# Optimization experiments

Hardware: AMD Instinct MI355X
Metric: run time of the kernel (lower is better)

Reference implementation:

```python
import math
import jax, jax.numpy as jnp
from jax import lax

D_MODEL = 1024
BATCH = 32
SEQ = 2048
DEPTH = 4

HEAD_DIM = 64
QBLOCK = 128
A_HEADS = 8
A_KV = 2
A_WINDOW = 128
B_HEADS = 8
B_KV = 2
CMP_BLOCK = 32
CMP_STRIDE = 16
CMP_HIDDEN = 128
SEL_BLOCK = 64
SEL_TOPN = 16
B_WINDOW = 512
SEL_QCHUNK = 16
C_HEADS = 8
BRANCH_WIDTH = 512
N_BRANCH = 3
REL_BUCKETS = 32
REL_MAX_DIST = 128
D_FF = 2816
FFN_RES = 0.5
N_SUB = 3
EPS = 1e-6
IN_WIDTH = (A_HEADS + 2 * A_KV) * HEAD_DIM + (B_HEADS + 6 * B_KV) * HEAD_DIM + 3 * B_HEADS + 3 * C_HEADS * HEAD_DIM + N_BRANCH * D_MODEL


def in_layout():
    widths = [
        ("a_q", A_HEADS * HEAD_DIM), ("a_k", A_KV * HEAD_DIM), ("a_v", A_KV * HEAD_DIM),
        ("b_q", B_HEADS * HEAD_DIM),
        ("b_k_cmp", B_KV * HEAD_DIM), ("b_v_cmp", B_KV * HEAD_DIM),
        ("b_k_slc", B_KV * HEAD_DIM), ("b_v_slc", B_KV * HEAD_DIM),
        ("b_k_win", B_KV * HEAD_DIM), ("b_v_win", B_KV * HEAD_DIM),
        ("b_gate", 3 * B_HEADS),
        ("c_q", C_HEADS * HEAD_DIM), ("c_k", C_HEADS * HEAD_DIM), ("c_v", C_HEADS * HEAD_DIM),
        ("merge_gate", N_BRANCH * D_MODEL),
    ]
    out, off = {}, 0
    for name, w in widths:
        out[name] = (off, off + w)
        off += w
    return out


def rms_norm(x, gain):
    x32 = x.astype(jnp.float32)
    y = x32 * lax.rsqrt(jnp.mean(x32 * x32, axis=-1, keepdims=True) + EPS)
    return (y * gain.astype(jnp.float32)).astype(x.dtype)


def swiglu(h, w_gate, w_up, w_down):
    return (jax.nn.silu(h @ w_gate) * (h @ w_up)) @ w_down


def t5_bucket(dist):
    max_exact = REL_BUCKETS // 2
    d = jnp.maximum(dist, 0)
    ratio = jnp.log(jnp.maximum(d, 1).astype(jnp.float32) / max_exact) / math.log(REL_MAX_DIST / max_exact)
    large = jnp.minimum(max_exact + (ratio * (REL_BUCKETS - max_exact)).astype(jnp.int32), REL_BUCKETS - 1)
    return jnp.where(d < max_exact, d, large)


def masked_softmax(logits, mask):
    logits = jnp.where(mask, logits.astype(jnp.float32), -1e30)
    m = jnp.max(logits, axis=-1, keepdims=True)
    e = jnp.where(mask, jnp.exp(logits - m), 0.0)
    s = jnp.sum(e, axis=-1, keepdims=True)
    return e / jnp.where(s > 0, s, 1.0)


def band_bias(table, window):
    dist = window + jnp.arange(QBLOCK)[:, None] - jnp.arange(window + QBLOCK)[None, :]
    return jnp.moveaxis(table[t5_bucket(dist)], -1, 0).astype(jnp.float32)


def banded_attention(q, k, v, bias, window, sink):
    bsz, g, hpg, s, dh = q.shape
    nblk = s // QBLOCK
    span = window + QBLOCK
    kp = jnp.pad(k, ((0, 0), (0, 0), (window, 0), (0, 0)))
    vp = jnp.pad(v, ((0, 0), (0, 0), (window, 0), (0, 0)))
    qb = jnp.moveaxis(q.reshape(bsz, g, hpg, nblk, QBLOCK, dh), 3, 0)
    iq = jnp.arange(QBLOCK)[:, None]
    jk = jnp.arange(span)[None, :]
    dist = window + iq - jk
    in_band = (dist >= 0) & (dist < window)
    scale = 1.0 / math.sqrt(dh)

    def block(args):
        qi, blk = args
        start = blk * QBLOCK
        kb = lax.dynamic_slice_in_dim(kp, start, span, axis=2)
        vb = lax.dynamic_slice_in_dim(vp, start, span, axis=2)
        mask = in_band & (start - window + jk >= 0)
        logits = jnp.einsum('bghqd,bgkd->bghqk', qi, kb).astype(jnp.float32) * scale + bias
        logits = jnp.where(mask, logits, -1e30)
        if sink is None:
            p = jax.nn.softmax(logits, axis=-1)
        else:
            sk = sink.astype(jnp.float32)[None, :, :, None, None]
            m = jnp.maximum(jnp.max(logits, axis=-1, keepdims=True), sk)
            e = jnp.exp(logits - m)
            p = e / (jnp.sum(e, axis=-1, keepdims=True) + jnp.exp(sk - m))
        return jnp.einsum('bghqk,bgkd->bghqd', p.astype(vb.dtype), vb)

    out = lax.map(block, (qb, jnp.arange(nblk)))
    return jnp.moveaxis(out, 0, 3).reshape(bsz, g, hpg, s, dh)


def swa_sink_attention(q, k, v, sinks, rel_table_a):
    bsz, s, _ = q.shape
    hpg = A_HEADS // A_KV
    qh = q.reshape(bsz, s, A_KV, hpg, HEAD_DIM).transpose(0, 2, 3, 1, 4)
    kh = k.reshape(bsz, s, A_KV, HEAD_DIM).transpose(0, 2, 1, 3)
    vh = v.reshape(bsz, s, A_KV, HEAD_DIM).transpose(0, 2, 1, 3)
    bias = band_bias(rel_table_a, A_WINDOW).reshape(A_KV, hpg, QBLOCK, A_WINDOW + QBLOCK)
    o = banded_attention(qh, kh, vh, bias, A_WINDOW, sinks.reshape(A_KV, hpg))
    return o.transpose(0, 3, 1, 2, 4).reshape(bsz, s, A_HEADS * HEAD_DIM)


def nsa_compress(kv, pos, w1, w2):
    bsz, s, _ = kv.shape
    ncmp = (s - CMP_BLOCK) // CMP_STRIDE + 1
    kv_r = kv.reshape(bsz, s, B_KV, HEAD_DIM)
    idx = jnp.arange(ncmp)[:, None] * CMP_STRIDE + jnp.arange(CMP_BLOCK)[None, :]
    blocks = kv_r[:, idx] + pos[None, None, :, None, :]
    flat = blocks.transpose(0, 3, 1, 2, 4).reshape(bsz, B_KV, ncmp, CMP_BLOCK * HEAD_DIM)
    return jax.nn.gelu(flat @ w1) @ w2


def nsa_selected_attention(qh, k_slc, v_slc, sel_idx, rel_table_b):
    bsz, g, hpg, s, dh = qh.shape
    nsel = s // SEL_BLOCK
    n_top = sel_idx.shape[-1]
    nk = n_top * SEL_BLOCK
    nchunk = s // SEL_QCHUNK
    kb = k_slc.reshape(bsz, nsel, SEL_BLOCK, g, dh).transpose(0, 3, 1, 2, 4)
    vb = v_slc.reshape(bsz, nsel, SEL_BLOCK, g, dh).transpose(0, 3, 1, 2, 4)
    qc = jnp.moveaxis(qh.reshape(bsz, g, hpg, nchunk, SEL_QCHUNK, dh), 3, 0)
    ic = jnp.moveaxis(sel_idx.reshape(bsz, g, nchunk, SEL_QCHUNK, n_top), 2, 0)
    tc = jnp.arange(s).reshape(nchunk, SEL_QCHUNK)
    table = rel_table_b.reshape(REL_BUCKETS, g, hpg).transpose(1, 0, 2)
    gidx = jnp.arange(g)[None, :, None, None]
    gather = jax.vmap(jax.vmap(lambda blocks, ix: blocks[ix]))
    scale = 1.0 / math.sqrt(dh)

    def chunk(args):
        qi, ii, ti = args
        kg = gather(kb, ii).reshape(bsz, g, SEL_QCHUNK, nk, dh)
        vg = gather(vb, ii).reshape(bsz, g, SEL_QCHUNK, nk, dh)
        kpos = (ii[..., None] * SEL_BLOCK + jnp.arange(SEL_BLOCK)).reshape(bsz, g, SEL_QCHUNK, nk)
        dist = ti[None, None, :, None] - kpos
        bias = jnp.moveaxis(table[gidx, t5_bucket(dist)], -1, 2)
        logits = jnp.einsum('bghqd,bgqkd->bghqk', qi, kg).astype(jnp.float32) * scale + bias
        p = masked_softmax(logits, (dist >= 0)[:, :, None])
        return jnp.einsum('bghqk,bgqkd->bghqd', p.astype(vg.dtype), vg)

    out = lax.map(chunk, (qc, ic, tc))
    return jnp.moveaxis(out, 0, 3).reshape(bsz, g, hpg, s, dh)


def nsa_attention(q, k_cmp, v_cmp, k_slc, v_slc, k_win, v_win, gate_logits, cmp_pos, cmp_w1, cmp_w2, rel_table_b):
    bsz, s, _ = q.shape
    g, hpg = B_KV, B_HEADS // B_KV
    qh = q.reshape(bsz, s, g, hpg, HEAD_DIM).transpose(0, 2, 3, 1, 4)
    t = jnp.arange(s)
    scale = 1.0 / math.sqrt(HEAD_DIM)
    kc = nsa_compress(k_cmp, cmp_pos[0], cmp_w1[0], cmp_w2[0])
    vc = nsa_compress(v_cmp, cmp_pos[1], cmp_w1[1], cmp_w2[1])
    ncmp = kc.shape[2]
    cstart = jnp.arange(ncmp) * CMP_STRIDE
    cmp_mask = (cstart + CMP_BLOCK - 1)[None, :] <= t[:, None]
    logits_c = jnp.einsum('bghsd,bgnd->bghsn', qh, kc).astype(jnp.float32) * scale
    p_cmp = masked_softmax(logits_c, cmp_mask)
    o_cmp = jnp.einsum('bghsn,bgnd->bghsd', p_cmp.astype(vc.dtype), vc)
    nsel = s // SEL_BLOCK
    sstart = jnp.arange(nsel) * SEL_BLOCK
    overlap = ((cstart[:, None] < sstart[None, :] + SEL_BLOCK) & (cstart[:, None] + CMP_BLOCK > sstart[None, :])).astype(jnp.float32)
    imp = jnp.einsum('bgsn,nj->bgsj', jnp.sum(p_cmp, axis=2), overlap)
    cur = t // SEL_BLOCK
    jsel = jnp.arange(nsel)[None, :]
    forced = (jsel == 0) | (jsel == cur[:, None]) | (jsel == cur[:, None] - 1)
    future = sstart[None, :] > t[:, None]
    prio = jnp.where(forced, jnp.inf, jnp.where(future, -jnp.inf, imp))
    _, sel_idx = lax.top_k(prio, min(SEL_TOPN, nsel))
    o_slc = nsa_selected_attention(qh, k_slc, v_slc, sel_idx, rel_table_b)
    kw = k_win.reshape(bsz, s, g, HEAD_DIM).transpose(0, 2, 1, 3)
    vw = v_win.reshape(bsz, s, g, HEAD_DIM).transpose(0, 2, 1, 3)
    bias_w = band_bias(rel_table_b, B_WINDOW).reshape(g, hpg, QBLOCK, B_WINDOW + QBLOCK)
    o_win = banded_attention(qh, kw, vw, bias_w, B_WINDOW, None)
    gates = jax.nn.sigmoid(gate_logits.astype(jnp.float32)).reshape(bsz, s, 3, g, hpg).transpose(2, 0, 3, 4, 1)[..., None]
    gates = gates.astype(q.dtype)
    o = gates[0] * o_cmp + gates[1] * o_slc + gates[2] * o_win
    return o.transpose(0, 3, 1, 2, 4).reshape(bsz, s, B_HEADS * HEAD_DIM)


def stick_breaking_attention(q, k, v):
    bsz, s, _ = q.shape
    qh = q.reshape(bsz, s, C_HEADS, HEAD_DIM).transpose(0, 2, 1, 3)
    kh = k.reshape(bsz, s, C_HEADS, HEAD_DIM).transpose(0, 2, 1, 3)
    vh = v.reshape(bsz, s, C_HEADS, HEAD_DIM).transpose(0, 2, 1, 3)
    scale = 1.0 / math.sqrt(HEAD_DIM)
    outs = []
    for blk in range(s // QBLOCK):
        s0, s1 = blk * QBLOCK, (blk + 1) * QBLOCK
        z = jnp.einsum('bhqd,bhkd->bhqk', qh[:, :, s0:s1], kh[:, :, :s1]).astype(jnp.float32) * scale
        strict = jnp.arange(s1)[None, :] < jnp.arange(s0, s1)[:, None]
        log_keep = jnp.where(strict, jax.nn.log_sigmoid(-z), 0.0)
        later = lax.cumsum(log_keep, axis=3, reverse=True) - log_keep
        w = jnp.where(strict, jnp.exp(jax.nn.log_sigmoid(z) + later), 0.0)
        outs.append(jnp.einsum('bhqk,bhkd->bhqd', w.astype(vh.dtype), vh[:, :, :s1]))
    o = jnp.concatenate(outs, axis=2)
    return o.transpose(0, 2, 1, 3).reshape(bsz, s, C_HEADS * HEAD_DIM)


def token_mixing(u, w_in, sinks, cmp_pos, cmp_w1, cmp_w2, w_branch, w_out, rel_bias):
    lay = in_layout()

    def proj(name):
        a, b = lay[name]
        return u @ w_in[:, a:b]

    y_a = swa_sink_attention(proj("a_q"), proj("a_k"), proj("a_v"), sinks, rel_bias[:, :A_HEADS])
    y_b = nsa_attention(proj("b_q"), proj("b_k_cmp"), proj("b_v_cmp"), proj("b_k_slc"), proj("b_v_slc"),
                        proj("b_k_win"), proj("b_v_win"), proj("b_gate"), cmp_pos, cmp_w1, cmp_w2,
                        rel_bias[:, A_HEADS:A_HEADS + B_HEADS])
    y_c = stick_breaking_attention(proj("c_q"), proj("c_k"), proj("c_v"))
    bsz, s, _ = u.shape
    gates = jax.nn.sigmoid(proj("merge_gate")).reshape(bsz, s, N_BRANCH, D_MODEL)
    merged = (gates[:, :, 0] * (y_a @ w_branch[0]) + gates[:, :, 1] * (y_b @ w_branch[1])
              + gates[:, :, 2] * (y_c @ w_branch[2]))
    return merged @ w_out


# ... rest of the reference not shown
```

## Files before the change

kernel.hip:

```cpp
#include <hip/hip_runtime.h>
#include <hip/hip_cooperative_groups.h>
#include <cstdio>
#include <cstdint>
namespace cg = cooperative_groups;

#ifndef MK_PER_PHASE_LAUNCH
#define MK_PER_PHASE_LAUNCH 0
#endif

#ifndef PHMASK
#define PHMASK 0xFFFF
#endif
#define PHON(k) ((PHMASK >> (k)) & 1)
#ifndef REPMASK
#define REPMASK 0
#endif
#define NREP(k) (1 + ((REPMASK >> (k)) & 1))
#define LAS __attribute__((address_space(3)))
typedef unsigned short bf16_t;
typedef short bf16x8 __attribute__((ext_vector_type(8)));
typedef float f32x4 __attribute__((ext_vector_type(4)));
typedef float f32x2 __attribute__((ext_vector_type(2)));
typedef unsigned u32x4 __attribute__((ext_vector_type(4)));
typedef unsigned u32x2 __attribute__((ext_vector_type(2)));
// ... 497 lines not shown
                float mx = -1e30f;
#pragma unroll
                for (int nt = 0; nt < 4; ++nt)
#pragma unroll
                    for (int j = 0; j < 4; ++j) { const int dist = dbase - (16 * nt + j); const bool valid = (unsigned)dist < (unsigned)W;
                        const unsigned di = (unsigned)dist < 127u ? (unsigned)dist : 127u;
                        const float lg = valid ? (s[qt][nt][j] * C1 + lut[di]) : -1e30f; s[qt][nt][j] = lg; mx = fmaxf(mx, lg); }
                mx = fmaxf(mx, __shfl_xor(mx, 16)); mx = fmaxf(mx, __shfl_xor(mx, 32));
                mnew = fmaxf(mrun[qt], mx); alpha = __builtin_amdgcn_exp2f(mrun[qt] - mnew);
#pragma unroll
                for (int nt = 0; nt < 4; ++nt)
#pragma unroll
                    for (int j = 0; j < 4; ++j) s[qt][nt][j] = __builtin_amdgcn_exp2f(s[qt][nt][j] - mnew);
            }
            float ps = 0.f;
#pragma unroll
            for (int nt = 0; nt < 4; ++nt) ps += (s[qt][nt][0] + s[qt][nt][1]) + (s[qt][nt][2] + s[qt][nt][3]);
            lrun[qt] = lrun[qt] * alpha + ps;
            if (__any(mnew > mrun[qt])) {
#pragma unroll
                for (int dt = 0; dt < 4; ++dt) o[qt][dt] = o[qt][dt] * alpha; }
            mrun[qt] = mnew;
        }
        bf16x8 pb[2][2];
#pragma unroll
        for (int qt = 0; qt < 2; ++qt)
#pragma unroll
            for (int p = 0; p < 2; ++p) { u32x4 w; w.x = cvtpk(s[qt][2 * p][0], s[qt][2 * p][1]); w.y = cvtpk(s[qt][2 * p][2], s[qt][2 * p][3]);
                w.z = cvtpk(s[qt][2 * p + 1][0], s[qt][2 * p + 1][1]); w.w = cvtpk(s[qt][2 * p + 1][2], s[qt][2 * p + 1][3]); pb[qt][p] = __builtin_bit_cast(bf16x8, w); }
#pragma unroll
        for (int dt = 0; dt < 4; ++dt)
#pragma unroll
            for (int p = 0; p < 2; ++p) {
#pragma unroll
                for (int qt = 0; qt < 2; ++qt) o[qt][dt] = MFMA16(vfr[dt][p], pb[qt][p], o[qt][dt]); }
        }
        LDS_BARRIER();
        kb = kbn; kbn = kbnn; buf ^= 1;
    }
#pragma unroll
    for (int qt = 0; qt < 2; ++qt) { float l = lrun[qt]; l += __shfl_xor(l, 16); l += __shfl_xor(l, 32);
        const float inv = 1.f / l;
#pragma unroll
        for (int dt = 0; dt < 4; ++dt) o[qt][dt] = o[qt][dt] * inv; }
}

constexpr int AW_VT = 0, AW_LUT = 8 * ATT_TILE;
template <int MODE>
__device__ __forceinline__ void attn_wave(LAS unsigned char* lds, const bf16_t* qkv, bf16_t* Yout, const float* sinks, int wi) {
    int tid_ = threadIdx.x; asm volatile("" : "+v"(tid_));
    const int lane = tid_ & 63, wid = __builtin_amdgcn_readfirstlane(tid_ >> 6), c = lane & 15, g = lane >> 4;
    constexpr float LOG2E = 1.4426950408889634f, C1 = 0.125f * LOG2E;
    constexpr int NQT = 4;
    const int qb = wi & 31, h = (wi >> 5) & 7, b = wi >> 8; const int q0 = qb * 64;
    const bf16_t* base = qkv + (size_t)b * SEQ * QP;
    const bf16_t* qp = base + (MODE == MODE_A ? C_AQ + h * 64 : C_CQ + h * 64);
    const bf16_t* kp = base + (MODE == MODE_A ? C_AK + (h >> 2) * 64 : C_CK + h * 64);
    const bf16_t* vp = base + (MODE == MODE_A ? C_AV + (h >> 2) * 64 : C_CV + h * 64);
    LAS unsigned char* Vs = lds + AW_VT + wid * ATT_TILE;
    const LAS float* lutp = (const LAS float*)(lds + AW_LUT) + h * 128;
    bf16x8 qf[NQT][2];
#pragma unroll
    for (int qt = 0; qt < NQT; ++qt)
#pragma unroll
        for (int ks = 0; ks < 2; ++ks) qf[qt][ks] = *(const bf16x8*)(qp + (size_t)(q0 + qt * 16 + c) * QP + ks * 32 + g * 8);
    f32x4 o[NQT][4];
#pragma unroll
    for (int qt = 0; qt < NQT; ++qt)
#pragma unroll
        for (int dt = 0; dt < 4; ++dt) o[qt][dt] = (f32x4){0.f, 0.f, 0.f, 0.f};
    float mrun[NQT], lrun[NQT], carry[NQT];
#pragma unroll
    for (int qt = 0; qt < NQT; ++qt) { mrun[qt] = -1e30f; lrun[qt] = 0.f; carry[qt] = 0.f; }
    const int kb_hi = (q0 + 63) >> 5;
    int kb_lo = 0;
    if (MODE == MODE_A) { const int lo = q0 - 127; kb_lo = lo > 0 ? (lo >> 5) : 0; }
    for (int kb = kb_hi; kb >= kb_lo; --kb) {
        const int k0 = kb * 32;
        u32x4 vr[4];
#pragma unroll
        for (int i = 0; i < 4; ++i) { const int e = lane + 64 * i; vr[i] = *(const u32x4*)(vp + (size_t)(k0 + (e >> 3)) * QP + (e & 7) * 8); }
        bf16x8 kf[2][2];
#pragma unroll
        for (int nt = 0; nt < 2; ++nt)
#pragma unroll
            for (int ks = 0; ks < 2; ++ks) kf[nt][ks] = *(const bf16x8*)(kp + (size_t)(k0 + 16 * nt + c) * QP + ks * 32 + g * 8);
#pragma unroll
        for (int i = 0; i < 4; ++i) { const int e = lane + 64 * i; *(LAS u32x4*)(Vs + (e >> 3) * KPB + (e & 7) * 16) = vr[i]; }
        bf16x8 vfr[4];
        { const LAS unsigned char* vb = Vs + (4 * g + (c >> 2)) * KPB + (c & 3) * 8;
#pragma unroll
          for (int dt = 0; dt < 4; ++dt) vfr[dt] = vfrag(vb + dt * 32); }
        __builtin_amdgcn_sched_barrier(0);
#pragma unroll
        for (int qt = 0; qt < NQT; ++qt) {
            bool live = (k0 <= q0 + 16 * qt + 15);
            if (MODE == MODE_A) live = live && (q0 + 16 * qt - (k0 + 31) < 128);
            if (MODE == MODE_C) { const bool dq = __all(carry[qt] < -150.1f); live = live && !dq; }
            if (!live) continue;
            f32x4 s[2];
#pragma unroll
            for (int nt = 0; nt < 2; ++nt) { f32x4 z = (f32x4){0.f, 0.f, 0.f, 0.f}; z = MFMA16(kf[nt][0], qf[qt][0], z); s[nt] = MFMA16(kf[nt][1], qf[qt][1], z); }
            const int dbase = q0 + 16 * qt + c - k0 - 4 * g;
            if (MODE == MODE_A) {
                float mx = -1e30f;
#pragma unroll
                for (int nt = 0; nt < 2; ++nt)
#pragma unroll
                    for (int j = 0; j < 4; ++j) { const int dist = dbase - (16 * nt + j); const bool valid = (unsigned)dist < 128u;
                        const float bias2 = lutp[dist & 127];
                        const float lg = valid ? (s[nt][j] * C1 + bias2) : -1e30f; s[nt][j] = lg; mx = fmaxf(mx, lg); }
                mx = fmaxf(mx, __shfl_xor(mx, 16)); mx = fmaxf(mx, __shfl_xor(mx, 32));
                const float mnew = fmaxf(mrun[qt], mx); const float alpha = __builtin_amdgcn_exp2f(mrun[qt] - mnew); mrun[qt] = mnew;
                float ps = 0.f;
#pragma unroll
                for (int nt = 0; nt < 2; ++nt)
#pragma unroll
                    for (int j = 0; j < 4; ++j) { const float p = __builtin_amdgcn_exp2f(s[nt][j] - mnew); s[nt][j] = p; ps += p; }
                lrun[qt] = lrun[qt] * alpha + ps;
#pragma unroll
                for (int dt = 0; dt < 4; ++dt) o[qt][dt] = o[qt][dt] * alpha;
            } else {
                float lk[2][4], c4[2];
#pragma unroll
                for (int nt = 0; nt < 2; ++nt) { c4[nt] = 0.f;
#pragma unroll
                    for (int j = 0; j < 4; ++j) { const bool valid = (dbase - (16 * nt + j)) > 0; const float z = s[nt][j] * C1;
                        const float e = __builtin_amdgcn_exp2f(-fabsf(z));
                        const float sp = fmaxf(z, 0.f) + __builtin_amdgcn_logf(1.f + e);
                        lk[nt][j] = valid ? -sp : 0.f; s[nt][j] = valid ? (z - sp) : -1e30f; c4[nt] += lk[nt][j]; } }
                float after = 0.f;
#pragma unroll
                for (int nt = 1; nt >= 0; --nt) {
                    const float v1 = __shfl_xor(c4[nt], 16), v2 = __shfl_xor(c4[nt], 32), v3 = __shfl_xor(c4[nt], 48);
                    const float G = (((g ^ 1) > g) ? v1 : 0.f) + (((g ^ 2) > g) ? v2 : 0.f) + (((g ^ 3) > g) ? v3 : 0.f);
                    const float T = c4[nt] + v1 + v2 + v3;
                    float sfx = carry[qt] + after + G;
#pragma unroll
                    for (int j = 3; j >= 0; --j) { const float w = __builtin_amdgcn_exp2f(s[nt][j] + sfx); s[nt][j] = w; sfx += lk[nt][j]; }
                    after += T;
                }
                carry[qt] += after;
            }
            u32x4 w; w.x = cvtpk(s[0][0], s[0][1]); w.y = cvtpk(s[0][2], s[0][3]); w.z = cvtpk(s[1][0], s[1][1]); w.w = cvtpk(s[1][2], s[1][3]);
            const bf16x8 pb = __builtin_bit_cast(bf16x8, w);
#pragma unroll
            for (int dt = 0; dt < 4; ++dt) o[qt][dt] = MFMA16(vfr[dt], pb, o[qt][dt]);
        }
        if (MODE == MODE_C) {
            bool dn = (k0 <= q0);
#pragma unroll
            for (int qt = 0; qt < NQT; ++qt) dn = dn && (carry[qt] < -150.1f);
            if (__all(dn)) break;
        }
    }
    if (MODE == MODE_A) {
        const float sk2 = sinks[h] * LOG2E;
#pragma unroll
        for (int qt = 0; qt < NQT; ++qt) { float l = lrun[qt]; l += __shfl_xor(l, 16); l += __shfl_xor(l, 32);
            l += __builtin_amdgcn_exp2f(sk2 - mrun[qt]);
            const float inv = 1.f / l;
#pragma unroll
            for (int dt = 0; dt < 4; ++dt) o[qt][dt] = o[qt][dt] * inv; }
    }
#pragma unroll
    for (int qt = 0; qt < NQT; ++qt) { const size_t row = (size_t)b * SEQ + q0 + qt * 16 + c;
        u32x2 pk[4];
#pragma unroll
        for (int dt = 0; dt < 4; ++dt) { pk[dt].x = cvtpk(o[qt][dt][0], o[qt][dt][1]); pk[dt].y = cvtpk(o[qt][dt][2], o[qt][dt][3]); }
        store_row16(Yout + row * YP + h * 64, g, pk); }
}

template <int MODE>
__device__ __forceinline__ void attn_pass128(LAS unsigned char* lds, const bf16_t* qkv, int b, int gk, int q0, const float* relb_b, const unsigned* selrow,
                                             const bf16_t* addsrc, int addpitch, bf16_t* Yb) {
    int tid_ = threadIdx.x; asm volatile("" : "+v"(tid_));
    const int tid = tid_, lane = tid & 63, wid = __builtin_amdgcn_readfirstlane(tid >> 6), c = lane & 15, g = lane >> 4;
    constexpr int W = (MODE == MODE_BWIN) ? 512 : 1 << 20;
    constexpr float LOG2E = 1.4426950408889634f, C1 = 0.125f * LOG2E;
    constexpr int NQT = 4;
    const bf16_t* base = qkv + (size_t)b * SEQ * QP;
    const int hh = wid & 3, h = gk * 4 + hh;
    const bf16_t* qp = base + C_BQ + h * 64;
    const bf16_t* kp = base + (MODE == MODE_BSLC ? C_BKS : C_BKW) + gk * 64;
    const bf16_t* vp = base + (MODE == MODE_BSLC ? C_BVS : C_BVW) + gk * 64;
    LAS float* lutw = (LAS float*)(lds + ATT_LUT);
    const LAS float* lut = lutw + hh * 128;
    const int qw0 = q0 + (wid >> 2) * 64;
    bf16x8 qf[NQT][2];
#pragma unroll
    for (int qt = 0; qt < NQT; ++qt)
#pragma unroll
        for (int ks = 0; ks < 2; ++ks) qf[qt][ks] = *(const bf16x8*)(qp + (size_t)(qw0 + qt * 16 + c) * QP + ks * 32 + g * 8);
    const int kb_hi = (q0 + 127) >> 6;
    unsigned todo;
    unsigned sel[NQT] = {0xffffffffu, 0xffffffffu, 0xffffffffu, 0xffffffffu};
    unsigned selq[NQT] = {0xffffffffu, 0xffffffffu, 0xffffffffu, 0xffffffffu};
    if (MODE == MODE_BSLC) {
#pragma unroll
        for (int qt = 0; qt < NQT; ++qt) { sel[qt] = selrow[qw0 + 16 * qt + c]; unsigned u = sel[qt];
#pragma unroll
            for (int off = 1; off < 64; off <<= 1) u |= __shfl_xor(u, off);
            selq[qt] = __builtin_amdgcn_readfirstlane(u); }
        unsigned v = selrow[q0 + lane] | selrow[q0 + 64 + lane];
#pragma unroll
        for (int off = 1; off < 64; off <<= 1) v |= __shfl_xor(v, off);
        todo = __builtin_amdgcn_readfirstlane(v) & (0xffffffffu >> (31 - kb_hi));
    } else {
        const int lo = q0 - 511; const int kb_lo = lo > 0 ? (lo >> 6) : 0;
        todo = (0xffffffffu >> (31 - kb_hi)) & (0xffffffffu << kb_lo);
    }
    __syncthreads();
    if (tid < 512) { const int e = tid; lutw[e] = relb_b[(int)T5B[e & 127] * 16 + gk * 4 + (e >> 7)] * LOG2E; }
    const float bias_far = relb_b[31 * 16 + h] * LOG2E;
    f32x4 o[NQT][4];
    float mrun[NQT], lrun[NQT];
#pragma unroll
    for (int qt = 0; qt < NQT; ++qt) { mrun[qt] = -1e30f; lrun[qt] = 0.f;
#pragma unroll
        for (int dt = 0; dt < 4; ++dt) o[qt][dt] = (f32x4){0.f, 0.f, 0.f, 0.f}; }
    const int skey = tid >> 3, sch = tid & 7;
    const unsigned soff = skey * KPB + sch * 16;
    u32x4 kreg, vreg;
    int kb = 31 - __builtin_clz(todo); todo &= ~(1u << kb);
    { const size_t ro = (size_t)(kb * 64 + skey) * QP + sch * 8; kreg = *(const u32x4*)(kp + ro); vreg = *(const u32x4*)(vp + ro); }
    *(LAS u32x4*)(lds + ATT_KS + soff) = kreg; *(LAS u32x4*)(lds + ATT_VS + soff) = vreg;
    int kbn = todo ? 31 - __builtin_clz(todo) : -1; if (kbn >= 0) todo &= ~(1u << kbn);
    if (kbn >= 0) { const size_t ro = (size_t)(kbn * 64 + skey) * QP + sch * 8; kreg = *(const u32x4*)(kp + ro); vreg = *(const u32x4*)(vp + ro); }
    LDS_BARRIER();
    int buf = 0;
    while (kb >= 0) {
        const int kbnn = todo ? 31 - __builtin_clz(todo) : -1; if (kbnn >= 0) todo &= ~(1u << kbnn);
        if (kbn >= 0) { *(LAS u32x4*)(lds + ATT_KS + (buf ^ 1) * ATT_TILE + soff) = kreg; *(LAS u32x4*)(lds + ATT_VS + (buf ^ 1) * ATT_TILE + soff) = vreg; }
        if (kbnn >= 0) { const size_t ro = (size_t)(kbnn * 64 + skey) * QP + sch * 8; kreg = *(const u32x4*)(kp + ro); vreg = *(const u32x4*)(vp + ro); }
        const LAS unsigned char* Ks = lds + ATT_KS + buf * ATT_TILE; const LAS unsigned char* Vs = lds + ATT_VS + buf * ATT_TILE;
        const int k0 = kb * 64;
        bool lv[NQT]; bool need = false;
#pragma unroll
        for (int qt = 0; qt < NQT; ++qt) { bool l_ = (k0 <= qw0 + 16 * qt + 15) && ((qw0 + 16 * qt - (k0 + 63)) < W);
            if (MODE == MODE_BSLC) l_ = l_ && (((selq[qt] >> kb) & 1u) != 0u);
            lv[qt] = l_; need = need || l_; }
        if (need) {
        bf16x8 kfr[4][2], vfr[4][2];
#pragma unroll
        for (int nt = 0; nt < 4; ++nt) { kfr[nt][0] = *(const LAS bf16x8*)(Ks + (16 * nt + c) * KPB + g * 16); kfr[nt][1] = *(const LAS bf16x8*)(Ks + (16 * nt + c) * KPB + 64 + g * 16); }
        { const LAS unsigned char* vb = Vs + (4 * g + (c >> 2)) * KPB + (c & 3) * 8;
#pragma unroll
          for (int dt = 0; dt < 4; ++dt)
#pragma unroll
            for (int p = 0; p < 2; ++p) vfr[dt][p] = vfrag(vb + 32 * p * KPB + dt * 32); }
        __builtin_amdgcn_sched_barrier(0);
#pragma unroll
        for (int qt = 0; qt < NQT; ++qt) {
            if (!lv[qt]) continue;
            const int tq0 = qw0 + 16 * qt;
            f32x4 s[4];
#pragma unroll
            for (int nt = 0; nt < 4; ++nt) { f32x4 z = (f32x4){0.f, 0.f, 0.f, 0.f}; z = MFMA16(kfr[nt][0], qf[qt][0], z); s[nt] = MFMA16(kfr[nt][1], qf[qt][1], z); }
            const bool far = (tq0 - (k0 + 63)) >= 113;
            const bool fast = far && ((tq0 + 15 - k0) < W);
            const bool selb = (MODE == MODE_BSLC) ? (((sel[qt] >> kb) & 1u) != 0u) : true;
            float mnew, alpha;
            if (fast) {
                float mx = fmaxf(fmaxf(s[0][0], s[0][1]), fmaxf(s[0][2], s[0][3]));
#pragma unroll
                for (int nt = 1; nt < 4; ++nt) mx = fmaxf(mx, fmaxf(fmaxf(s[nt][0], s[nt][1]), fmaxf(s[nt][2], s[nt][3])));
                mx = fmaxf(mx, __shfl_xor(mx, 16)); mx = fmaxf(mx, __shfl_xor(mx, 32));
                const float mxl = selb ? (mx * C1 + bias_far) : -1e30f;
                mnew = fmaxf(mrun[qt], mxl); alpha = __builtin_amdgcn_exp2f(mrun[qt] - mnew);
                const float c1 = selb ? C1 : 0.f, c2 = selb ? (bias_far - mnew) : -1e30f;
#pragma unroll
                for (int nt = 0; nt < 4; ++nt)
#pragma unroll
                    for (int j = 0; j < 4; ++j) s[nt][j] = __builtin_amdgcn_exp2f(s[nt][j] * c1 + c2);
            } else {
                const int dbase = selb ? (tq0 + c - k0 - 4 * g) : -(1 << 22);
                float mx = -1e30f;
#pragma unroll
                for (int nt = 0; nt < 4; ++nt)
#pragma unroll
                    for (int j = 0; j < 4; ++j) { const int dist = dbase - (16 * nt + j); const bool valid = (unsigned)dist < (unsigned)W;
                        const unsigned di = (unsigned)dist < 127u ? (unsigned)dist : 127u;
                        const float lg = valid ? (s[nt][j] * C1 + lut[di]) : -1e30f; s[nt][j] = lg; mx = fmaxf(mx, lg); }
                mx = fmaxf(mx, __shfl_xor(mx, 16)); mx = fmaxf(mx, __shfl_xor(mx, 32));
                mnew = fmaxf(mrun[qt], mx); alpha = __builtin_amdgcn_exp2f(mrun[qt] - mnew);
#pragma unroll
                for (int nt = 0; nt < 4; ++nt)
#pragma unroll
                    for (int j = 0; j < 4; ++j) s[nt][j] = __builtin_amdgcn_exp2f(s[nt][j] - mnew);
            }
            float ps = 0.f;
#pragma unroll
            for (int nt = 0; nt < 4; ++nt) ps += (s[nt][0] + s[nt][1]) + (s[nt][2] + s[nt][3]);
            lrun[qt] = lrun[qt] * alpha + ps;
            if (__any(mnew > mrun[qt])) {
#pragma unroll
                for (int dt = 0; dt < 4; ++dt) o[qt][dt] = o[qt][dt] * alpha; }
            mrun[qt] = mnew;
            bf16x8 pb[2];
#pragma unroll
            for (int p = 0; p < 2; ++p) { u32x4 w; w.x = cvtpk(s[2 * p][0], s[2 * p][1]); w.y = cvtpk(s[2 * p][2], s[2 * p][3]);
                w.z = cvtpk(s[2 * p + 1][0], s[2 * p + 1][1]); w.w = cvtpk(s[2 * p + 1][2], s[2 * p + 1][3]); pb[p] = __builtin_bit_cast(bf16x8, w); }
#pragma unroll
            for (int dt = 0; dt < 4; ++dt)
#pragma unroll
                for (int p = 0; p < 2; ++p) o[qt][dt] = MFMA16(vfr[dt][p], pb[p], o[qt][dt]);
        }
        }
        LDS_BARRIER();
        kb = kbn; kbn = kbnn; buf ^= 1;
    }
    const int par = g & 1; const int gidx = (MODE == MODE_BSLC) ? 8 : 16;
#pragma unroll
    for (int qt = 0; qt < NQT; ++qt) { float l = lrun[qt]; l += __shfl_xor(l, 16); l += __shfl_xor(l, 32);
        const size_t row = (size_t)b * SEQ + qw0 + qt * 16 + c;
        const float sc = sigmoidf_(bf2f(qkv[row * QP + C_BG + gidx + h])) / l;
#pragma unroll
        for (int pr = 0; pr < 2; ++pr) {
            const f32x4 ra = o[qt][2 * pr] * sc, rb = o[qt][2 * pr + 1] * sc;
            float lo[4], hi[4];
#pragma unroll
            for (int e = 0; e < 4; ++e) { const auto sw = __builtin_amdgcn_permlane16_swap(__float_as_uint(ra[e]), __float_as_uint(rb[e]), false, false); lo[e] = __uint_as_float(sw[0]); hi[e] = __uint_as_float(sw[1]); }
            const int dofs = h * 64 + 16 * (2 * pr + par) + 4 * (g - par);
            const u32x4 old = *(const u32x4*)(addsrc + row * addpitch + dofs);
            u32x4 w; w.x = cvtpk(lo[0] + bflo(old.x), lo[1] + bfhi(old.x)); w.y = cvtpk(lo[2] + bflo(old.y), lo[3] + bfhi(old.y));
            w.z = cvtpk(hi[0] + bflo(old.z), hi[1] + bfhi(old.z)); w.w = cvtpk(hi[2] + bflo(old.w), hi[3] + bfhi(old.w));
            *(u32x4*)(Yb + row * YP + dofs) = w; } }
}
__device__ __forceinline__ void item_attn_b128(LAS unsigned char* lds, const bf16_t* qkv, bf16_t* Yb, const bf16_t* Ycmp, const float* relb, const unsigned* selm, int it) {
    const int t128 = 15 - (it >> 6), gk = it & 1, b = (it >> 1) & 31; const int q0 = t128 * 128;
    attn_pass128<MODE_BSLC>(lds, qkv, b, gk, q0, relb + 8, selm + ((size_t)b * 2 + gk) * SEQ, Ycmp, 512, Yb);
    attn_pass128<MODE_BWIN>(lds, qkv, b, gk, q0, relb + 8, nullptr, Yb, YP, Yb);
}

__device__ __forceinline__ void item_attn_b(LAS unsigned char* lds, const bf16_t* qkv, bf16_t* Yb, const bf16_t* Ycmp, const float* relb, const unsigned* selm, int it) {
    const int t64 = 31 - (it >> 6), gk = it & 1, b = (it >> 1) & 31; const int q0 = t64 * 64; const bf16_t* base = qkv + (size_t)b * SEQ * QP;
    int tid_ = threadIdx.x; asm volatile("" : "+v"(tid_));
    const int lane = tid_ & 63, wid = tid_ >> 6, c = lane & 15, g = lane >> 4;
    const int h = gk * 4 + (wid & 3), qw0 = q0 + (wid >> 2) * 32;
    f32x4 o1[2][4], o2[2][4];
    attn_pass<MODE_BSLC>(lds, base, gk, q0, relb + 8, selm + ((size_t)b * 2 + gk) * SEQ, o1);
    attn_pass<MODE_BWIN>(lds, base, gk, q0, relb + 8, nullptr, o2);
#pragma unroll
    for (int qt = 0; qt < 2; ++qt) { const size_t row = (size_t)b * SEQ + qw0 + qt * 16 + c;
        const float g1 = sigmoidf_(bf2f(qkv[row * QP + C_BG + 8 + h])), g2 = sigmoidf_(bf2f(qkv[row * QP + C_BG + 16 + h]));
        const int par = g & 1;
#pragma unroll
        for (int pr = 0; pr < 2; ++pr) {
            const f32x4 ra = o1[qt][2 * pr] * g1 + o2[qt][2 * pr] * g2, rb = o1[qt][2 * pr + 1] * g1 + o2[qt][2 * pr + 1] * g2;
            float lo[4], hi[4];
#pragma unroll
            for (int e = 0; e < 4; ++e) { const auto sw = __builtin_amdgcn_permlane16_swap(__float_as_uint(ra[e]), __float_as_uint(rb[e]), false, false); lo[e] = __uint_as_float(sw[0]); hi[e] = __uint_as_float(sw[1]); }
            const int dofs = h * 64 + 16 * (2 * pr + par) + 4 * (g - par);
            const u32x4 old = *(const u32x4*)(Ycmp + row * 512 + dofs);
            u32x4 w; w.x = cvtpk(lo[0] + bflo(old.x), lo[1] + bfhi(old.x)); w.y = cvtpk(lo[2] + bflo(old.y), lo[3] + bfhi(old.y));
            w.z = cvtpk(hi[0] + bflo(old.z), hi[1] + bfhi(old.z)); w.w = cvtpk(hi[2] + bflo(old.w), hi[3] + bfhi(old.w));
            *(u32x4*)(Yb + row * YP + dofs) = w; } }
}

__device__ __forceinline__ void item_cmpk(const bf16_t* qkv, const bf16_t* Wb, const float* hb, bf16_t* KC, int it, int wsub) {
    int tid_ = threadIdx.x; asm volatile("" : "+v"(tid_));
    const int lane = tid_ & 63, wid = wsub, c = lane & 15, g = lane >> 4;
    const int ty = it & 1, gk = (it >> 1) & 1, b = it >> 2;
    const int n = 16 * wid + c, nn = n < 127 ? n : 126;
    const bf16_t* src = qkv + ((size_t)b * SEQ + 16 * nn) * QP + (ty ? C_BVC : C_BKC) + gk * 64 + g * 8;
    const bf16_t* w1t = Wb + W_1 + (size_t)ty * 128 * 2048 + (size_t)c * 2048 + g * 8;
    f32x4 hT[8];
#pragma unroll
    for (int ht = 0; ht < 8; ++ht) hT[ht] = (f32x4){0.f, 0.f, 0.f, 0.f};
#pragma unroll 2
    for (int ks = 0; ks < 64; ++ks) {
        const bf16x8 bfrag = *(const bf16x8*)(src + (size_t)(ks >> 1) * QP + (ks & 1) * 32);
#pragma unroll
        for (int ht = 0; ht < 8; ++ht) { const bf16x8 afrag = *(const bf16x8*)(w1t + (size_t)ht * 16 * 2048 + ks * 32); hT[ht] = MFMA16(afrag, bfrag, hT[ht]); }
    }
#pragma unroll
    for (int ht = 0; ht < 8; ++ht)
#pragma unroll
        for (int j = 0; j < 4; ++j) { const float x = hT[ht][j] + hb[ty * 128 + 16 * ht + 4 * g + j]; const float u = 0.7978845608028654f * (x + 0.044715f * x * x * x);
            const float th = 1.f - 2.f * fast_rcp(1.f + __expf(2.f * u)); hT[ht][j] = 0.5f * x * (1.f + th); }
    f32x4 oT[4];
#pragma unroll
    for (int dt = 0; dt < 4; ++dt) oT[dt] = (f32x4){0.f, 0.f, 0.f, 0.f};
    const bf16_t* w2t = Wb + W_2 + (size_t)ty * 64 * 128;
#pragma unroll
// ... 190 lines not shown
            else if (kind == K_G2) { Ag = BIG; Bg = Wb + W_D + (size_t)j * DM * FF; Nn = DM; Kk = FF; S_.em = 0; E.O = Y; E.ldc = DM; E.ncols = DM; }
            else if (kind == K_GIN) { Ag = H; Bg = Wb + W_IN; Nn = NIN; Kk = DM; S_.em = 0; E.O = BIG; E.ldc = QP; E.ncols = QP; }
            else if (kind == K_FUSED) { Ag = H; Bg = Wb + W_IN + (size_t)NIN * DM; Nn = DM; Kk = DM; S_.em = 5; E.O = MG; E.ldc = DM; E.ncols = DM; }
            else { Ag = MG; Bg = Wb + W_O; Nn = DM; Kk = DM; S_.em = 0; E.O = Y; E.ldc = DM; E.ncols = DM; }
            g.ld = Kk;
            S_.init(M, Nn, G, (int)blockIdx.x);
            S_.A = (const char*)Ag; S_.B = (const char*)Bg; S_.tstep = (size_t)256 * Kk * 2; S_.nt = Kk / 64;
            S_.fused = (kind == K_FUSED) ? 1 : 0;
            S_.Hh = (const char*)H; S_.Wmg = (const char*)(Wb + W_IN + (size_t)NIN * DM); S_.Yab = (const char*)Y; S_.Yc = (const char*)Yc; S_.WbT = (const char*)WbT;
            { int tq_ = threadIdx.x; asm volatile("" : "+v"(tq_)); pg8::utab_build(lds, S_, tq_); }
            pg8::TabSched T_{lds};
            pg8::gemm_phase<pg8::EpiGen>(lds, g, T_, E);
        } else if (kind == K_MODS) {
            if (G > 144) { if ((int)blockIdx.x < 72) phase_mods(lds, a.in[1], a.in[3], a.in[4], mods); else phase_conv(lds, a, 0, 72, G - 72); }
            else { phase_mods(lds, a.in[1], a.in[3], a.in[4], mods); phase_conv(lds, a, 0, 0, G); }
        } else if (kind == K_INIT || kind == K_ROW) {
            const bool init = (kind == K_INIT);
            const bool last = (!init && l == DEPTH - 1 && i == 2);
            const int ln_ = init ? 0 : (i == 2 ? l + 1 : l), in_ = init ? 0 : (i == 2 ? 0 : i + 1);
            if (!init && i == 2 && !last) phase_conv(lds, a, l + 1, 0, G);
            const bool first = init || (l == 0 && i == 0), l3i1 = (!init && l == DEPTH - 1 && i == 1);
            const void* xs_ = first ? (const void*)x_in : last ? (const void*)Yc : (const void*)a.out;
            void* xd_ = l3i1 ? (void*)Yc : (void*)a.out;
            phase_rowwise(xs_, !first, xd_, !last, Y, H, mods, l, i, ln_post + ((size_t)l * 3 + i) * DM, i == 1 ? 1.0f : 0.5f, last ? 0 : ln_, in_, ln_pre + ((size_t)(last ? 0 : ln_) * 3 + in_) * DM, !init, !last);
        } else if (kind == K_ATT1) {
            {
                LAS float* lt = (LAS float*)(lds + AW_LUT);
                int t0_ = threadIdx.x; asm volatile("" : "+v"(t0_));
                for (int e = t0_; e < 8 * 128; e += 512) lt[e] = relb[(int)T5B[e & 127] * 16 + (e >> 7)] * 1.4426950408889634f;
                __syncthreads();
            }
            int t1_ = threadIdx.x; asm volatile("" : "+v"(t1_));
            const int wv = blockIdx.x * 8 + __builtin_amdgcn_readfirstlane(t1_ >> 6), NWV = G * 8;
            (void)wv; (void)NWV;
            unsigned* qctr = (unsigned*)a.ws + 8192 + ph;
            for (;;) {
                unsigned v_ = 0u; if ((t1_ & 63) == 0) v_ = atomicAdd(qctr, 1u);
                const int it = (int)__builtin_amdgcn_readfirstlane(v_);
                if (it >= 1024 + 8192 + 8192) break;
                if (it < 1024) item_cmpk(BIG, Wb, hb, KC, it >> 3, it & 7);
                else if (it < 1024 + 8192) attn_wave<MODE_C>(lds, BIG, Yc, nullptr, it - 1024);
                else attn_wave<MODE_A>(lds, BIG, Ya, a.in[11] + l * 8, it - 1024 - 8192);
            }
        } else if (kind == K_CMP) {
            for (int it = blockIdx.x; it < 1024; it += G) item_attn_cmp(lds, BIG, KC, Ycmp, selm, it);
        } else {
            unsigned* qctr = (unsigned*)a.ws + 8192 + ph;
            volatile LAS unsigned* qslot = (volatile LAS unsigned*)(lds + LDS_BYTES - 32);
            for (;;) {
                __syncthreads();
                if (threadIdx.x == 0) qslot[0] = atomicAdd(qctr, 1u);
                __syncthreads();
                const int it = (int)qslot[0];
                if (it >= 1024) break;
                item_attn_b128(lds, BIG, Yb, Ycmp, relb, selm, it);
            }
        }
        __syncthreads();
        }
        if (ph + 1 < hi) { if (ph == 0) grid.sync(); else xcd_barrier(xbar); }
    }
}

extern "C" void kernel_launch(void* const* d_in, const int* in_sizes, int n_in, void* d_out, int out_size, void* d_ws, size_t ws_size, hipStream_t stream) {
    static int grid = 0;
    if (grid == 0) {
        if (n_in != 17 || in_sizes[0] != M * DM || out_size != M * DM || ws_size < WS_END) { fprintf(stderr, "kernel_launch: unexpected shapes / workspace (n_in %d ws %zu)\n", n_in, ws_size); grid = -1; return; }
        int dev = 0, cus = 0, per_cu = 0;
        (void)hipGetDevice(&dev); (void)hipDeviceGetAttribute(&cus, hipDeviceAttributeMultiprocessorCount, dev);
        (void)hipFuncSetAttribute((const void*)mega_fwd, hipFuncAttributeMaxDynamicSharedMemorySize, LDS_BYTES);
        (void)hipOccupancyMaxActiveBlocksPerMultiprocessor(&per_cu, (const void*)mega_fwd, 512, LDS_BYTES);
        if (per_cu < 1) per_cu = 1;
        grid = cus * per_cu;
        (void)hipGetLastError();
    }
    if (grid < 0) return;
    if (hipMemsetAsync(d_ws, 0, 65536, stream) != hipSuccess) { fprintf(stderr, "kernel_launch: memset of barrier words failed\n"); return; }
    Args a{};
    for (int i = 0; i < 17; ++i) a.in[i] = (const float*)d_in[i];
    a.out = (float*)d_out; a.ws = (unsigned char*)d_ws;
#if MK_PER_PHASE_LAUNCH
    for (int p = 0; p < NPHASES; ++p) { a.ph_lo = p; a.ph_hi = p + 1; hipLaunchKernelGGL(mega_fwd, dim3(grid), dim3(512), LDS_BYTES, stream, a); }
#else
    a.ph_lo = 0; a.ph_hi = NPHASES;
    void* args[] = {&a};
    hipError_t e = hipLaunchCooperativeKernel((const void*)mega_fwd, dim3(grid), dim3(512), args, LDS_BYTES, stream);
    if (e != hipSuccess) fprintf(stderr, "cooperative launch failed: %s (grid %d)\n", hipGetErrorString(e), grid);
#endif
}
```

Baseline: 18.81 ms.

## Remap sliding-window attention to 16-row tiles across GQA heads; revert branch-B to 64-row items

In sliding-window attention mode, each wave now handles 16 query rows for the 4 query heads that share a KV head, instead of 64 rows of one head. Each K/V block load is therefore reused across heads, and the wave loops over fewer key blocks because the causal window span is shorter. The 128-query branch-B pass is deleted, and the scheduler goes back to the 64-query item_attn_b with 2048 items. This changes per-item work and LDS tiling, so it may affect load balance and K/V reuse in either direction.

```diff
diff --git a/kernel.hip b/kernel.hip
--- a/kernel.hip
+++ b/kernel.hip
@@ -573,7 +573,9 @@
     const int lane = tid_ & 63, wid = __builtin_amdgcn_readfirstlane(tid_ >> 6), c = lane & 15, g = lane >> 4;
     constexpr float LOG2E = 1.4426950408889634f, C1 = 0.125f * LOG2E;
     constexpr int NQT = 4;
-    const int qb = wi & 31, h = (wi >> 5) & 7, b = wi >> 8; const int q0 = qb * 64;
+    const int qb = (MODE == MODE_A) ? (wi & 127) : (wi & 31), h = (MODE == MODE_A) ? ((wi >> 7) & 1) * 4 : ((wi >> 5) & 7), b = wi >> 8;
+    const int q0 = (MODE == MODE_A) ? qb * 16 : qb * 64;
+    constexpr int QSTEP = (MODE == MODE_A) ? 0 : 16, HSTEP = (MODE == MODE_A) ? 1 : 0;
     const bf16_t* base = qkv + (size_t)b * SEQ * QP;
     const bf16_t* qp = base + (MODE == MODE_A ? C_AQ + h * 64 : C_CQ + h * 64);
     const bf16_t* kp = base + (MODE == MODE_A ? C_AK + (h >> 2) * 64 : C_CK + h * 64);
@@ -584,7 +586,7 @@
 #pragma unroll
     for (int qt = 0; qt < NQT; ++qt)
 #pragma unroll
-        for (int ks = 0; ks < 2; ++ks) qf[qt][ks] = *(const bf16x8*)(qp + (size_t)(q0 + qt * 16 + c) * QP + ks * 32 + g * 8);
+        for (int ks = 0; ks < 2; ++ks) qf[qt][ks] = *(const bf16x8*)(qp + (size_t)(q0 + qt * QSTEP + c) * QP + qt * HSTEP * 64 + ks * 32 + g * 8);
     f32x4 o[NQT][4];
 #pragma unroll
     for (int qt = 0; qt < NQT; ++qt)
@@ -593,7 +595,7 @@
     float mrun[NQT], lrun[NQT], carry[NQT];
 #pragma unroll
     for (int qt = 0; qt < NQT; ++qt) { mrun[qt] = -1e30f; lrun[qt] = 0.f; carry[qt] = 0.f; }
-    const int kb_hi = (q0 + 63) >> 5;
+    const int kb_hi = (MODE == MODE_A) ? ((q0 + 15) >> 5) : ((q0 + 63) >> 5);
     int kb_lo = 0;
     if (MODE == MODE_A) { const int lo = q0 - 127; kb_lo = lo > 0 ? (lo >> 5) : 0; }
     for (int kb = kb_hi; kb >= kb_lo; --kb) {
@@ -615,21 +617,21 @@
         __builtin_amdgcn_sched_barrier(0);
 #pragma unroll
         for (int qt = 0; qt < NQT; ++qt) {
-            bool live = (k0 <= q0 + 16 * qt + 15);
-            if (MODE == MODE_A) live = live && (q0 + 16 * qt - (k0 + 31) < 128);
+            bool live = (k0 <= q0 + QSTEP * qt + 15);
+            if (MODE == MODE_A) live = live && (q0 + QSTEP * qt - (k0 + 31) < 128);
             if (MODE == MODE_C) { const bool dq = __all(carry[qt] < -150.1f); live = live && !dq; }
             if (!live) continue;
             f32x4 s[2];
 #pragma unroll
             for (int nt = 0; nt < 2; ++nt) { f32x4 z = (f32x4){0.f, 0.f, 0.f, 0.f}; z = MFMA16(kf[nt][0], qf[qt][0], z); s[nt] = MFMA16(kf[nt][1], qf[qt][1], z); }
-            const int dbase = q0 + 16 * qt + c - k0 - 4 * g;
+            const int dbase = q0 + QSTEP * qt + c - k0 - 4 * g;
             if (MODE == MODE_A) {
                 float mx = -1e30f;
 #pragma unroll
                 for (int nt = 0; nt < 2; ++nt)
 #pragma unroll
                     for (int j = 0; j < 4; ++j) { const int dist = dbase - (16 * nt + j); const bool valid = (unsigned)dist < 128u;
-                        const float bias2 = lutp[dist & 127];
+                        const float bias2 = lutp[qt * HSTEP * 128 + (dist & 127)];
                         const float lg = valid ? (s[nt][j] * C1 + bias2) : -1e30f; s[nt][j] = lg; mx = fmaxf(mx, lg); }
                 mx = fmaxf(mx, __shfl_xor(mx, 16)); mx = fmaxf(mx, __shfl_xor(mx, 32));
                 const float mnew = fmaxf(mrun[qt], mx); const float alpha = __builtin_amdgcn_exp2f(mrun[qt] - mnew); mrun[qt] = mnew;
@@ -676,182 +678,20 @@
         }
     }
     if (MODE == MODE_A) {
-        const float sk2 = sinks[h] * LOG2E;
 #pragma unroll
         for (int qt = 0; qt < NQT; ++qt) { float l = lrun[qt]; l += __shfl_xor(l, 16); l += __shfl_xor(l, 32);
+            const float sk2 = sinks[h + qt * HSTEP] * LOG2E;
             l += __builtin_amdgcn_exp2f(sk2 - mrun[qt]);
             const float inv = 1.f / l;
 #pragma unroll
             for (int dt = 0; dt < 4; ++dt) o[qt][dt] = o[qt][dt] * inv; }
     }
 #pragma unroll
-    for (int qt = 0; qt < NQT; ++qt) { const size_t row = (size_t)b * SEQ + q0 + qt * 16 + c;
+    for (int qt = 0; qt < NQT; ++qt) { const size_t row = (size_t)b * SEQ + q0 + qt * QSTEP + c;
         u32x2 pk[4];
 #pragma unroll
         for (int dt = 0; dt < 4; ++dt) { pk[dt].x = cvtpk(o[qt][dt][0], o[qt][dt][1]); pk[dt].y = cvtpk(o[qt][dt][2], o[qt][dt][3]); }
-        store_row16(Yout + row * YP + h * 64, g, pk); }
-}
-
-template <int MODE>
-__device__ __forceinline__ void attn_pass128(LAS unsigned char* lds, const bf16_t* qkv, int b, int gk, int q0, const float* relb_b, const unsigned* selrow,
-                                             const bf16_t* addsrc, int addpitch, bf16_t* Yb) {
-    int tid_ = threadIdx.x; asm volatile("" : "+v"(tid_));
-    const int tid = tid_, lane = tid & 63, wid = __builtin_amdgcn_readfirstlane(tid >> 6), c = lane & 15, g = lane >> 4;
-    constexpr int W = (MODE == MODE_BWIN) ? 512 : 1 << 20;
-    constexpr float LOG2E = 1.4426950408889634f, C1 = 0.125f * LOG2E;
-    constexpr int NQT = 4;
-    const bf16_t* base = qkv + (size_t)b * SEQ * QP;
-    const int hh = wid & 3, h = gk * 4 + hh;
-    const bf16_t* qp = base + C_BQ + h * 64;
-    const bf16_t* kp = base + (MODE == MODE_BSLC ? C_BKS : C_BKW) + gk * 64;
-    const bf16_t* vp = base + (MODE == MODE_BSLC ? C_BVS : C_BVW) + gk * 64;
-    LAS float* lutw = (LAS float*)(lds + ATT_LUT);
-    const LAS float* lut = lutw + hh * 128;
-    const int qw0 = q0 + (wid >> 2) * 64;
-    bf16x8 qf[NQT][2];
-#pragma unroll
-    for (int qt = 0; qt < NQT; ++qt)
-#pragma unroll
-        for (int ks = 0; ks < 2; ++ks) qf[qt][ks] = *(const bf16x8*)(qp + (size_t)(qw0 + qt * 16 + c) * QP + ks * 32 + g * 8);
-    const int kb_hi = (q0 + 127) >> 6;
-    unsigned todo;
-    unsigned sel[NQT] = {0xffffffffu, 0xffffffffu, 0xffffffffu, 0xffffffffu};
-    unsigned selq[NQT] = {0xffffffffu, 0xffffffffu, 0xffffffffu, 0xffffffffu};
-    if (MODE == MODE_BSLC) {
-#pragma unroll
-        for (int qt = 0; qt < NQT; ++qt) { sel[qt] = selrow[qw0 + 16 * qt + c]; unsigned u = sel[qt];
-#pragma unroll
-            for (int off = 1; off < 64; off <<= 1) u |= __shfl_xor(u, off);
-            selq[qt] = __builtin_amdgcn_readfirstlane(u); }
-        unsigned v = selrow[q0 + lane] | selrow[q0 + 64 + lane];
-#pragma unroll
-        for (int off = 1; off < 64; off <<= 1) v |= __shfl_xor(v, off);
-        todo = __builtin_amdgcn_readfirstlane(v) & (0xffffffffu >> (31 - kb_hi));
-    } else {
-        const int lo = q0 - 511; const int kb_lo = lo > 0 ? (lo >> 6) : 0;
-        todo = (0xffffffffu >> (31 - kb_hi)) & (0xffffffffu << kb_lo);
-    }
-    __syncthreads();
-    if (tid < 512) { const int e = tid; lutw[e] = relb_b[(int)T5B[e & 127] * 16 + gk * 4 + (e >> 7)] * LOG2E; }
-    const float bias_far = relb_b[31 * 16 + h] * LOG2E;
-    f32x4 o[NQT][4];
-    float mrun[NQT], lrun[NQT];
-#pragma unroll
-    for (int qt = 0; qt < NQT; ++qt) { mrun[qt] = -1e30f; lrun[qt] = 0.f;
-#pragma unroll
-        for (int dt = 0; dt < 4; ++dt) o[qt][dt] = (f32x4){0.f, 0.f, 0.f, 0.f}; }
-    const int skey = tid >> 3, sch = tid & 7;
-    const unsigned soff = skey * KPB + sch * 16;
-    u32x4 kreg, vreg;
-    int kb = 31 - __builtin_clz(todo); todo &= ~(1u << kb);
-    { const size_t ro = (size_t)(kb * 64 + skey) * QP + sch * 8; kreg = *(const u32x4*)(kp + ro); vreg = *(const u32x4*)(vp + ro); }
-    *(LAS u32x4*)(lds + ATT_KS + soff) = kreg; *(LAS u32x4*)(lds + ATT_VS + soff) = vreg;
-    int kbn = todo ? 31 - __builtin_clz(todo) : -1; if (kbn >= 0) todo &= ~(1u << kbn);
-    if (kbn >= 0) { const size_t ro = (size_t)(kbn * 64 + skey) * QP + sch * 8; kreg = *(const u32x4*)(kp + ro); vreg = *(const u32x4*)(vp + ro); }
-    LDS_BARRIER();
-    int buf = 0;
-    while (kb >= 0) {
-        const int kbnn = todo ? 31 - __builtin_clz(todo) : -1; if (kbnn >= 0) todo &= ~(1u << kbnn);
-        if (kbn >= 0) { *(LAS u32x4*)(lds + ATT_KS + (buf ^ 1) * ATT_TILE + soff) = kreg; *(LAS u32x4*)(lds + ATT_VS + (buf ^ 1) * ATT_TILE + soff) = vreg; }
-        if (kbnn >= 0) { const size_t ro = (size_t)(kbnn * 64 + skey) * QP + sch * 8; kreg = *(const u32x4*)(kp + ro); vreg = *(const u32x4*)(vp + ro); }
-        const LAS unsigned char* Ks = lds + ATT_KS + buf * ATT_TILE; const LAS unsigned char* Vs = lds + ATT_VS + buf * ATT_TILE;
-        const int k0 = kb * 64;
-        bool lv[NQT]; bool need = false;
-#pragma unroll
-        for (int qt = 0; qt < NQT; ++qt) { bool l_ = (k0 <= qw0 + 16 * qt + 15) && ((qw0 + 16 * qt - (k0 + 63)) < W);
-            if (MODE == MODE_BSLC) l_ = l_ && (((selq[qt] >> kb) & 1u) != 0u);
-            lv[qt] = l_; need = need || l_; }
-        if (need) {
-        bf16x8 kfr[4][2], vfr[4][2];
-#pragma unroll
-        for (int nt = 0; nt < 4; ++nt) { kfr[nt][0] = *(const LAS bf16x8*)(Ks + (16 * nt + c) * KPB + g * 16); kfr[nt][1] = *(const LAS bf16x8*)(Ks + (16 * nt + c) * KPB + 64 + g * 16); }
-        { const LAS unsigned char* vb = Vs + (4 * g + (c >> 2)) * KPB + (c & 3) * 8;
-#pragma unroll
-          for (int dt = 0; dt < 4; ++dt)
-#pragma unroll
-            for (int p = 0; p < 2; ++p) vfr[dt][p] = vfrag(vb + 32 * p * KPB + dt * 32); }
-        __builtin_amdgcn_sched_barrier(0);
-#pragma unroll
-        for (int qt = 0; qt < NQT; ++qt) {
-            if (!lv[qt]) continue;
-            const int tq0 = qw0 + 16 * qt;
-            f32x4 s[4];
-#pragma unroll
-            for (int nt = 0; nt < 4; ++nt) { f32x4 z = (f32x4){0.f, 0.f, 0.f, 0.f}; z = MFMA16(kfr[nt][0], qf[qt][0], z); s[nt] = MFMA16(kfr[nt][1], qf[qt][1], z); }
-            const bool far = (tq0 - (k0 + 63)) >= 113;
-            const bool fast = far && ((tq0 + 15 - k0) < W);
-            const bool selb = (MODE == MODE_BSLC) ? (((sel[qt] >> kb) & 1u) != 0u) : true;
-            float mnew, alpha;
-            if (fast) {
-                float mx = fmaxf(fmaxf(s[0][0], s[0][1]), fmaxf(s[0][2], s[0][3]));
-#pragma unroll
-                for (int nt = 1; nt < 4; ++nt) mx = fmaxf(mx, fmaxf(fmaxf(s[nt][0], s[nt][1]), fmaxf(s[nt][2], s[nt][3])));
-                mx = fmaxf(mx, __shfl_xor(mx, 16)); mx = fmaxf(mx, __shfl_xor(mx, 32));
-                const float mxl = selb ? (mx * C1 + bias_far) : -1e30f;
-                mnew = fmaxf(mrun[qt], mxl); alpha = __builtin_amdgcn_exp2f(mrun[qt] - mnew);
-                const float c1 = selb ? C1 : 0.f, c2 = selb ? (bias_far - mnew) : -1e30f;
-#pragma unroll
-                for (int nt = 0; nt < 4; ++nt)
-#pragma unroll
-                    for (int j = 0; j < 4; ++j) s[nt][j] = __builtin_amdgcn_exp2f(s[nt][j] * c1 + c2);
-            } else {
-                const int dbase = selb ? (tq0 + c - k0 - 4 * g) : -(1 << 22);
-                float mx = -1e30f;
-#pragma unroll
-                for (int nt = 0; nt < 4; ++nt)
-#pragma unroll
-                    for (int j = 0; j < 4; ++j) { const int dist = dbase - (16 * nt + j); const bool valid = (unsigned)dist < (unsigned)W;
-                        const unsigned di = (unsigned)dist < 127u ? (unsigned)dist : 127u;
-                        const float lg = valid ? (s[nt][j] * C1 + lut[di]) : -1e30f; s[nt][j] = lg; mx = fmaxf(mx, lg); }
-                mx = fmaxf(mx, __shfl_xor(mx, 16)); mx = fmaxf(mx, __shfl_xor(mx, 32));
-                mnew = fmaxf(mrun[qt], mx); alpha = __builtin_amdgcn_exp2f(mrun[qt] - mnew);
-#pragma unroll
-                for (int nt = 0; nt < 4; ++nt)
-#pragma unroll
-                    for (int j = 0; j < 4; ++j) s[nt][j] = __builtin_amdgcn_exp2f(s[nt][j] - mnew);
-            }
-            float ps = 0.f;
-#pragma unroll
-            for (int nt = 0; nt < 4; ++nt) ps += (s[nt][0] + s[nt][1]) + (s[nt][2] + s[nt][3]);
-            lrun[qt] = lrun[qt] * alpha + ps;
-            if (__any(mnew > mrun[qt])) {
-#pragma unroll
-                for (int dt = 0; dt < 4; ++dt) o[qt][dt] = o[qt][dt] * alpha; }
-            mrun[qt] = mnew;
-            bf16x8 pb[2];
-#pragma unroll
-            for (int p = 0; p < 2; ++p) { u32x4 w; w.x = cvtpk(s[2 * p][0], s[2 * p][1]); w.y = cvtpk(s[2 * p][2], s[2 * p][3]);
-                w.z = cvtpk(s[2 * p + 1][0], s[2 * p + 1][1]); w.w = cvtpk(s[2 * p + 1][2], s[2 * p + 1][3]); pb[p] = __builtin_bit_cast(bf16x8, w); }
-#pragma unroll
-            for (int dt = 0; dt < 4; ++dt)
-#pragma unroll
-                for (int p = 0; p < 2; ++p) o[qt][dt] = MFMA16(vfr[dt][p], pb[p], o[qt][dt]);
-        }
-        }
-        LDS_BARRIER();
-        kb = kbn; kbn = kbnn; buf ^= 1;
-    }
-    const int par = g & 1; const int gidx = (MODE == MODE_BSLC) ? 8 : 16;
-#pragma unroll
-    for (int qt = 0; qt < NQT; ++qt) { float l = lrun[qt]; l += __shfl_xor(l, 16); l += __shfl_xor(l, 32);
-        const size_t row = (size_t)b * SEQ + qw0 + qt * 16 + c;
-        const float sc = sigmoidf_(bf2f(qkv[row * QP + C_BG + gidx + h])) / l;
-#pragma unroll
-        for (int pr = 0; pr < 2; ++pr) {
-            const f32x4 ra = o[qt][2 * pr] * sc, rb = o[qt][2 * pr + 1] * sc;
-            float lo[4], hi[4];
-#pragma unroll
-            for (int e = 0; e < 4; ++e) { const auto sw = __builtin_amdgcn_permlane16_swap(__float_as_uint(ra[e]), __float_as_uint(rb[e]), false, false); lo[e] = __uint_as_float(sw[0]); hi[e] = __uint_as_float(sw[1]); }
-            const int dofs = h * 64 + 16 * (2 * pr + par) + 4 * (g - par);
-            const u32x4 old = *(const u32x4*)(addsrc + row * addpitch + dofs);
-            u32x4 w; w.x = cvtpk(lo[0] + bflo(old.x), lo[1] + bfhi(old.x)); w.y = cvtpk(lo[2] + bflo(old.y), lo[3] + bfhi(old.y));
-            w.z = cvtpk(hi[0] + bflo(old.z), hi[1] + bfhi(old.z)); w.w = cvtpk(hi[2] + bflo(old.w), hi[3] + bfhi(old.w));
-            *(u32x4*)(Yb + row * YP + dofs) = w; } }
-}
-__device__ __forceinline__ void item_attn_b128(LAS unsigned char* lds, const bf16_t* qkv, bf16_t* Yb, const bf16_t* Ycmp, const float* relb, const unsigned* selm, int it) {
-    const int t128 = 15 - (it >> 6), gk = it & 1, b = (it >> 1) & 31; const int q0 = t128 * 128;
-    attn_pass128<MODE_BSLC>(lds, qkv, b, gk, q0, relb + 8, selm + ((size_t)b * 2 + gk) * SEQ, Ycmp, 512, Yb);
-    attn_pass128<MODE_BWIN>(lds, qkv, b, gk, q0, relb + 8, nullptr, Yb, YP, Yb);
+        store_row16(Yout + row * YP + (h + qt * HSTEP) * 64, g, pk); }
 }
 
 __device__ __forceinline__ void item_attn_b(LAS unsigned char* lds, const bf16_t* qkv, bf16_t* Yb, const bf16_t* Ycmp, const float* relb, const unsigned* selm, int it) {
@@ -1148,8 +988,8 @@
                 if (threadIdx.x == 0) qslot[0] = atomicAdd(qctr, 1u);
                 __syncthreads();
                 const int it = (int)qslot[0];
-                if (it >= 1024) break;
-                item_attn_b128(lds, BIG, Yb, Ycmp, relb, selm, it);
+                if (it >= 2048) break;
+                item_attn_b(lds, BIG, Yb, Ycmp, relb, selm, it);
             }
         }
         __syncthreads();
```

Measured after the change: 18.80 ms. Within noise of the previous version (-0.1%).
